# Kernel optimization log

Hardware: AMD Instinct MI355X
Metric: run time of the kernel (lower is better)

## Reference

```python
import jax, jax.numpy as jnp
from jax import lax
import numpy as np

D_MODEL = 1024
BATCH = 32
SEQ = 2048
DEPTH = 2
DEC_BATCH = 4
DEC_SEQ = 4096

GRID_W = 64
ATTN_HEADS = 8
ATTN_HEAD_DIM = 64
ATTN_WIDTH = ATTN_HEADS * ATTN_HEAD_DIM
WIN_ROWS = 8
WIN_COLS = 16
QBLK_COLS = 16
KBLK_COLS = QBLK_COLS + WIN_COLS
N_CBLK = GRID_W // QBLK_COLS
SSM_HEADS = 8
SSM_HEAD_DIM = 64
SSM_WIDTH = SSM_HEADS * SSM_HEAD_DIM
SSM_GROUPS = 2
SSM_STATE = 128
CONV_W = 5
CONV_DIM = SSM_WIDTH + 2 * SSM_GROUPS * SSM_STATE
CHUNK = 128
D_MIX = ATTN_WIDTH + SSM_WIDTH
D_IN_PROJ = 3 * ATTN_WIDTH + SSM_WIDTH + CONV_DIM + 2 * SSM_HEADS
SPLITS = [ATTN_WIDTH, 2 * ATTN_WIDTH, 3 * ATTN_WIDTH, 3 * ATTN_WIDTH + SSM_WIDTH,
          3 * ATTN_WIDTH + SSM_WIDTH + CONV_DIM]
D_FF = 2816
ALPHA = (2 * DEPTH) ** 0.25
BETA = (8 * DEPTH) ** -0.25
LN_EPS = 1e-5
RMS_EPS = 1e-6


def layer_norm(x, g, b):
    x32 = x.astype(jnp.float32)
    mu = jnp.mean(x32, axis=-1, keepdims=True)
    xc = x32 - mu
    var = jnp.mean(xc * xc, axis=-1, keepdims=True)
    y = xc * lax.rsqrt(var + LN_EPS) * g.astype(jnp.float32) + b.astype(jnp.float32)
    return y.astype(x.dtype)


def rms_norm(x, g):
    x32 = x.astype(jnp.float32)
    y = x32 * lax.rsqrt(jnp.mean(x32 * x32, axis=-1, keepdims=True) + RMS_EPS)
    return y * g.astype(jnp.float32)


def swiglu_ffn(x, w_gate, w_up, w_down):
    return (jax.nn.silu(x @ w_gate) * (x @ w_up)) @ w_down


def neighbourhood_attention(q, k, v, rpb):
    bsz, t, h, dh = q.shape
    rows = t // GRID_W
    kr = min(WIN_ROWS, rows)
    qcol = np.arange(GRID_W).reshape(N_CBLK, QBLK_COLS)
    kstart = np.clip(np.arange(N_CBLK) * QBLK_COLS - WIN_COLS // 2, 0, GRID_W - KBLK_COLS)
    kcol = kstart[:, None] + np.arange(KBLK_COLS)
    cstart = np.clip(qcol - WIN_COLS // 2, 0, GRID_W - WIN_COLS)
    col_valid = (kcol[:, None, :] >= cstart[:, :, None]) & (kcol[:, None, :] < cstart[:, :, None] + WIN_COLS)
    col_off = np.clip(kcol[:, None, :] - qcol[:, :, None] + WIN_COLS - 1, 0, 2 * WIN_COLS - 2)
    rpb_cols = jnp.where(col_valid, rpb[:, :, col_off].astype(jnp.float32), -jnp.inf)

    qg = q.reshape(bsz, rows, N_CBLK, QBLK_COLS, h, dh)
    kg_cols = k.reshape(bsz, rows, GRID_W, h, dh)[:, :, kcol]
    vg_cols = v.reshape(bsz, rows, GRID_W, h, dh)[:, :, kcol]

    def row_block(r):
        rs = jnp.clip(r - kr // 2, 0, rows - kr)
        k_blk = lax.dynamic_slice_in_dim(kg_cols, rs, kr, axis=1)
        v_blk = lax.dynamic_slice_in_dim(vg_cols, rs, kr, axis=1)
        q_blk = lax.dynamic_index_in_dim(qg, r, axis=1, keepdims=False)
        row_off = rs + jnp.arange(kr) - r + (WIN_ROWS - 1)
        bias = jnp.take(rpb_cols, row_off, axis=1).transpose(0, 2, 3, 1, 4)
        s = jnp.einsum('bjqhd,brjkhd->bhjqrk', q_blk, k_blk).astype(jnp.float32) + bias[None]
        p = jax.nn.softmax(s.reshape(s.shape[:4] + (kr * KBLK_COLS,)), axis=-1).reshape(s.shape)
        o = jnp.einsum('bhjqrk,brjkhd->bjqhd', p.astype(v.dtype), v_blk)
        return o.reshape(bsz, GRID_W, h, dh)

    out = lax.map(row_block, jnp.arange(rows))
    return jnp.moveaxis(out, 0, 1).reshape(bsz, t, h * dh)


def ssd_chunked(x, dt, a, b_mat, c_mat):
    bsz, t, h, p = x.shape
    g, n = b_mat.shape[2], b_mat.shape[3]
    e = h // g
    nc = t // CHUNK
    xd = (x.astype(jnp.float32) * dt[..., None]).reshape(bsz, nc, CHUNK, g, e, p)
    la = (dt * a).reshape(bsz, nc, CHUNK, g, e).transpose(0, 3, 4, 1, 2)
    a_cum = jnp.cumsum(la, axis=-1)
    bc = b_mat.astype(jnp.float32).reshape(bsz, nc, CHUNK, g, n)
    cc = c_mat.astype(jnp.float32).reshape(bsz, nc, CHUNK, g, n)
    cb = jnp.einsum('bclgn,bcsgn->bgcls', cc, bc)
    seg = a_cum[..., :, None] - a_cum[..., None, :]
    causal = np.tril(np.ones((CHUNK, CHUNK), dtype=bool))
    decay = jnp.exp(jnp.where(causal, seg, -jnp.inf))
    y_diag = jnp.einsum('bgcls,bgecls,bcsgep->bclgep', cb, decay, xd)
    decay_states = jnp.exp(a_cum[..., -1:] - a_cum)
    states = jnp.einsum('bclgn,bgecl,bclgep->bcgepn', bc, decay_states, xd)
    chunk_decay = jnp.exp(a_cum[..., -1])

    def step(hstate, inp):
        st, dec = inp
        return hstate * dec[..., None, None] + st, hstate

    _, prev = lax.scan(step, jnp.zeros_like(states[:, 0]),
                       (jnp.moveaxis(states, 1, 0), jnp.moveaxis(chunk_decay, 3, 0)))
    prev = jnp.moveaxis(prev, 0, 1)
    y_off = jnp.einsum('bclgn,bcgepn,bgecl->bclgep', cc, prev, jnp.exp(a_cum))
    return (y_diag + y_off).reshape(bsz, t, h, p)


def dwconv_centred(u, w, b):
    c = u.shape[-1]
    out = lax.conv_general_dilated(u, w[:, None, :].astype(u.dtype), window_strides=(1,),
                                   padding=[(CONV_W // 2, CONV_W // 2)],
                                   dimension_numbers=('NWC', 'WIO', 'NWC'), feature_group_count=c)
    return out + b


def ssd_mixer(z, xbc, dt_raw, conv_w, conv_b, dt_bias, a_log, d_skip, norm_g):
    bsz, t = z.shape[:2]
    xbc = jax.nn.silu(dwconv_centred(xbc, conv_w, conv_b))
    xs = xbc[..., :SSM_WIDTH].reshape(bsz, t, SSM_HEADS, SSM_HEAD_DIM)
    bm = xbc[..., SSM_WIDTH:SSM_WIDTH + SSM_GROUPS * SSM_STATE].reshape(bsz, t, SSM_GROUPS, SSM_STATE)
    cm = xbc[..., SSM_WIDTH + SSM_GROUPS * SSM_STATE:].reshape(bsz, t, SSM_GROUPS, SSM_STATE)
    dt = jax.nn.softplus(dt_raw.astype(jnp.float32).reshape(bsz, t, 2, SSM_HEADS) + dt_bias.astype(jnp.float32))
    a = -jnp.exp(a_log.astype(jnp.float32))
    y_f = ssd_chunked(xs, dt[:, :, 0], a[0], bm, cm)
    y_b = ssd_chunked(xs[:, ::-1], dt[:, ::-1, 1], a[1], bm[:, ::-1], cm[:, ::-1])[:, ::-1]
    y = y_f + y_b + d_skip.astype(jnp.float32)[:, None] * xs.astype(jnp.float32)
    y = y.reshape(bsz, t, SSM_WIDTH)
    return rms_norm(y * jax.nn.silu(z.astype(jnp.float32)), norm_g).astype(z.dtype)


def hybrid_mixer(x, w_in, conv_w, conv_b, dt_bias, a_log, d_skip, ssm_norm_g, attn_norm_g, rpb, w_out):
    bsz, t, _ = x.shape
    proj = x @ w_in
    q, k, v, z, xbc, dt_raw = jnp.split(proj, SPLITS, axis=-1)
    q = q.reshape(bsz, t, ATTN_HEADS, ATTN_HEAD_DIM) * (ATTN_HEAD_DIM ** -0.5)
    k = k.reshape(bsz, t, ATTN_HEADS, ATTN_HEAD_DIM)
    v = v.reshape(bsz, t, ATTN_HEADS, ATTN_HEAD_DIM)
    attn = rms_norm(neighbourhood_attention(q, k, v, rpb), attn_norm_g).astype(x.dtype)
    ssm = ssd_mixer(z, xbc, dt_raw, conv_w, conv_b, dt_bias, a_log, d_skip, ssm_norm_g)
    return jnp.concatenate([attn, ssm], axis=-1) @ w_out


def setup_inputs(seed: int = 0) -> dict:
    key = jax.random.key(seed)
    ks = jax.random.split(key, 26)
    nrm = lambda k, shape, s: jax.random.normal(k, shape, jnp.float32) * s
    dt0 = jnp.exp(jax.random.uniform(ks[10], (DEPTH, 2, SSM_HEADS), jnp.float32,
                                     minval=float(np.log(1e-3)), maxval=float(np.log(1e-1))))
    return {
        "x_prompt": nrm(ks[0], (BATCH, SEQ, D_MODEL), 1.0),
        "x_sample": nrm(ks[1], (DEC_BATCH, DEC_SEQ, D_MODEL), 1.0),
        "ffn1_w_gate": nrm(ks[2], (DEPTH, D_MODEL, D_FF), D_MODEL ** -0.5),
        "ffn1_w_up": nrm(ks[3], (DEPTH, D_MODEL, D_FF), D_MODEL ** -0.5),
        "ffn1_w_down": nrm(ks[4], (DEPTH, D_FF, D_MODEL), BETA * D_FF ** -0.5),
        "ln1_g": 1.0 + nrm(ks[5], (DEPTH, D_MODEL), 0.02),
        "ln1_b": nrm(ks[6], (DEPTH, D_MODEL), 0.02),
        "w_in": nrm(ks[7], (DEPTH, D_MODEL, D_IN_PROJ), D_MODEL ** -0.5),
        "conv_w": nrm(ks[8], (DEPTH, CONV_W, CONV_DIM), CONV_W ** -0.5),
        "conv_b": nrm(ks[9], (DEPTH, CONV_DIM), 0.01),
        "dt_bias": dt0 + jnp.log(-jnp.expm1(-dt0)),
        "a_log": jnp.log(jax.random.uniform(ks[11], (DEPTH, 2, SSM_HEADS), jnp.float32, minval=1.0, maxval=16.0)),
        "d_skip": 1.0 + nrm(ks[12], (DEPTH, SSM_HEADS), 0.02),
        "ssm_norm_g": 1.0 + nrm(ks[13], (DEPTH, SSM_WIDTH), 0.02),
        "attn_norm_g": 1.0 + nrm(ks[14], (DEPTH, ATTN_WIDTH), 0.02),
        "rpb": nrm(ks[15], (DEPTH, ATTN_HEADS, 2 * WIN_ROWS - 1, 2 * WIN_COLS - 1), 0.1),
        "w_out": nrm(ks[16], (DEPTH, D_MIX, D_MODEL), BETA * D_MIX ** -0.5),
        "ln2_g": 1.0 + nrm(ks[17], (DEPTH, D_MODEL), 0.02),
        "ln2_b": nrm(ks[18], (DEPTH, D_MODEL), 0.02),
        "ffn2_w_gate": nrm(ks[19], (DEPTH, D_MODEL, D_FF), D_MODEL ** -0.5),
        "ffn2_w_up": nrm(ks[20], (DEPTH, D_MODEL, D_FF), D_MODEL ** -0.5),
        "ffn2_w_down": nrm(ks[21], (DEPTH, D_FF, D_MODEL), BETA * D_FF ** -0.5),
        "ln3_g": 1.0 + nrm(ks[22], (DEPTH, D_MODEL), 0.02),
        "ln3_b": nrm(ks[23], (DEPTH, D_MODEL), 0.02),
    }


def reference(x_prompt, x_sample, ffn1_w_gate, ffn1_w_up, ffn1_w_down, ln1_g, ln1_b, w_in, conv_w, conv_b,
              dt_bias, a_log, d_skip, ssm_norm_g, attn_norm_g, rpb, w_out, ln2_g, ln2_b,
              ffn2_w_gate, ffn2_w_up, ffn2_w_down, ln3_g, ln3_b):
    def trunk(x):
        for l in range(DEPTH):
            x = layer_norm(ALPHA * x + 0.5 * swiglu_ffn(x, ffn1_w_gate[l], ffn1_w_up[l], ffn1_w_down[l]),
                           ln1_g[l], ln1_b[l])
            mix = hybrid_mixer(x, w_in[l], conv_w[l], conv_b[l], dt_bias[l], a_log[l], d_skip[l],
                               ssm_norm_g[l], attn_norm_g[l], rpb[l], w_out[l])
            x = layer_norm(ALPHA * x + mix, ln2_g[l], ln2_b[l])
            x = layer_norm(ALPHA * x + 0.5 * swiglu_ffn(x, ffn2_w_gate[l], ffn2_w_up[l], ffn2_w_down[l]),
                           ln3_g[l], ln3_b[l])
        return x

    y_prompt = trunk(x_prompt)
    y_sample = trunk(x_sample)
    return (y_prompt, y_sample)
```

## Files before the change

### kernel.hip

```cpp
#include <hip/hip_runtime.h>
#include <hip/hip_cooperative_groups.h>
#include <cstdio>
#include <cstdint>
namespace cg = cooperative_groups;
namespace pg8 {
#define PG8_LAS __attribute__((address_space(3)))
typedef unsigned short bf16_t;
typedef short bf16x8 __attribute__((ext_vector_type(8)));
typedef float f32x4 __attribute__((ext_vector_type(4)));
typedef unsigned u32x4 __attribute__((ext_vector_type(4)));
constexpr int BM = 256, BK = 64, HALF = 128, HTB = HALF * BK * 2  , STAGE_BYTES = 8 * HTB, NXCD = 8, WGM = 8;

__host__ __device__ __forceinline__ int lds_byte(int r, int c) { const int st = (r >> 4) * 2 + (c >> 5), rr = r & 15, cc = c & 31, ob = rr * 64 + cc * 2; return st * 1024 + (ob ^ (((ob >> 9) & 1) << 5)); }
__host__ __device__ __forceinline__ void stage_rc(int b, int& R, int& C) { const int st = b / 1024, sb = b % 1024, swz = sb ^ (((sb >> 9) & 1) << 5); R = (st >> 1) * 16 + swz / 64; C = (st & 1) * 32 + (swz % 64) / 2; }
__host__ __device__ __forceinline__ int perm32(int rho) { const int n = rho >> 4, i = rho & 15; return 8 * (i >> 2) + 4 * n + (i & 3); }

struct Unit { int pm, pn; };
struct Gemm { const bf16_t* A; const bf16_t* Bt; int M, N, K; };

struct StaticOrder {
    int nM, nN, nwg, G, c;
    __host__ __device__ void init(int M, int N, int G_, int c_) { nM = M / BM; nN = N / BM; nwg = nM * nN; G = G_; c = c_; }
    __host__ __device__ bool next(int i, Unit& u) const {
        const long L = (long)i * G + c; if (L >= nwg) return false;
        int wgid = (int)L; { const int q = nwg / NXCD, r = nwg % NXCD, xcd = wgid % NXCD, off = wgid / NXCD; wgid = (xcd < r ? xcd * (q + 1) : r * (q + 1) + (xcd - r) * q) + off; }
        const int nig = WGM * nN, gid = wgid / nig, fm = gid * WGM, gsz = (nM - fm) < WGM ? (nM - fm) : WGM;
        u.pm = fm + ((wgid % nig) % gsz); u.pn = (wgid % nig) / gsz; return true;
    }
    __device__ __forceinline__ void a_ready(const Unit&) const {}
    __device__ __forceinline__ void done(const Unit&) const {}
};

typedef float f32x2e __attribute__((ext_vector_type(2)));
typedef __bf16 bf16x2e __attribute__((ext_vector_type(2)));
__device__ __forceinline__ unsigned pkbf(float a, float b) { f32x2e v = {a, b}; bf16x2e r = __builtin_convertvector(v, bf16x2e); return __builtin_bit_cast(unsigned, r); }
__device__ __forceinline__ float silu_f(float g) { return g * __builtin_amdgcn_rcpf(1.f + __builtin_amdgcn_exp2f(-1.4426950408889634f * g)); }
constexpr float ALPHA_F = 1.4142135623730951f;
constexpr int MPROMPT = 65536;

struct EpiSwiGLU {
    static constexpr bool PERM = true, AFTER_DRAIN = false, MID = false;
    bf16_t* H; int ldh;
    __device__ __forceinline__ void operator()(const f32x4 (&acc)[2][2][4][2], const Unit& u, int wr, int wc, int fr, int fq) const {
        const int row0 = u.pm * BM + wr * 64 + fr, col0 = u.pn * HALF + wc * 32 + 8 * fq;
#pragma unroll
        for (int ai = 0; ai < 2; ++ai)
#pragma unroll
            for (int m = 0; m < 4; ++m) {
                bf16_t* p = H + (size_t)(row0 + ai * HALF + m * 16) * ldh + col0;
                const f32x4 g0 = acc[ai][0][m][0], g1 = acc[ai][0][m][1], u0 = acc[ai][1][m][0], u1 = acc[ai][1][m][1];
                u32x4 w;
                w.x = pkbf(silu_f(g0[0]) * u0[0], silu_f(g0[1]) * u0[1]); w.y = pkbf(silu_f(g0[2]) * u0[2], silu_f(g0[3]) * u0[3]);
                w.z = pkbf(silu_f(g1[0]) * u1[0], silu_f(g1[1]) * u1[1]); w.w = pkbf(silu_f(g1[2]) * u1[2], silu_f(g1[3]) * u1[3]);
                *(u32x4*)p = w;
            }
    }
};
struct EpiResid {
    static constexpr bool PERM = false, AFTER_DRAIN = false, MID = false;
    const float* r0; const float* r1; float* out; float scale;
    __device__ __forceinline__ void operator()(const f32x4 (&acc)[2][2][4][2], const Unit& u, int wr, int wc, int fr, int fq) const {
        const float* rbase = (u.pm * BM < MPROMPT) ? r0 : r1;
#pragma unroll
        for (int ai = 0; ai < 2; ++ai)
#pragma unroll
            for (int m = 0; m < 4; ++m) {
                const size_t roff = (size_t)(u.pm * BM + ai * HALF + wr * 64 + m * 16 + fr) * 1024;
#pragma unroll
                for (int bj = 0; bj < 2; ++bj)
#pragma unroll
                    for (int n = 0; n < 2; ++n) {
                        const int c = u.pn * BM + bj * HALF + wc * 32 + n * 16 + 4 * fq;
                        const f32x4 b = *(const f32x4*)(rbase + roff + c);
                        *(f32x4*)(out + roff + c) = b * ALPHA_F + acc[ai][bj][m][n] * scale;
                    }
            }
    }
};
struct EpiResidMix {
    static constexpr bool PERM = false, AFTER_DRAIN = false, MID = true;
    float* out; const float* ssq;
    __device__ __forceinline__ void mid(f32x4 (&acc)[2][2][4][2], const Unit& u, int wr, int wc, int fr, int fq) const {
#pragma unroll
        for (int ai = 0; ai < 2; ++ai)
#pragma unroll
            for (int m = 0; m < 4; ++m) { const int r = u.pm * BM + ai * HALF + wr * 64 + m * 16 + fr;
                const float f = sqrtf((ssq[81920 + r] * (1.f / 512.f) + 1e-6f) / (ssq[r] * (1.f / 512.f) + 1e-6f));
#pragma unroll
                for (int bj = 0; bj < 2; ++bj)
#pragma unroll
                    for (int n = 0; n < 2; ++n) acc[ai][bj][m][n] = acc[ai][bj][m][n] * f; }
    }
    __device__ __forceinline__ void operator()(const f32x4 (&acc)[2][2][4][2], const Unit& u, int wr, int wc, int fr, int fq) const {
#pragma unroll
        for (int ai = 0; ai < 2; ++ai)
#pragma unroll
            for (int m = 0; m < 4; ++m) { const int r = u.pm * BM + ai * HALF + wr * 64 + m * 16 + fr; const size_t roff = (size_t)r * 1024;
                const float f = 1.f / sqrtf(ssq[81920 + r] * (1.f / 512.f) + 1e-6f);
#pragma unroll
                for (int bj = 0; bj < 2; ++bj)
#pragma unroll
                    for (int n = 0; n < 2; ++n) { const int c = u.pn * BM + bj * HALF + wc * 32 + n * 16 + 4 * fq;
                        const f32x4 b = *(const f32x4*)(out + roff + c);
                        *(f32x4*)(out + roff + c) = b * ALPHA_F + acc[ai][bj][m][n] * f; } }
    }
};
struct EpiProj {
    static constexpr bool PERM = true, AFTER_DRAIN = false, MID = false;
    bf16_t* QKV; bf16_t* Z; bf16_t* XBC; float* DT;
    __device__ __forceinline__ void operator()(const f32x4 (&acc)[2][2][4][2], const Unit& u, int wr, int wc, int fr, int fq) const {
        const int row0 = u.pm * BM + wr * 64 + fr, pn = u.pn;
        if (pn == 12) {
            if (wc == 0 && fq < 2) {
#pragma unroll
                for (int ai = 0; ai < 2; ++ai)
#pragma unroll
                    for (int m = 0; m < 4; ++m) { float* p = DT + (size_t)(row0 + ai * HALF + m * 16) * 16 + 8 * fq;
                        *(f32x4*)p = acc[ai][0][m][0]; *(f32x4*)(p + 4) = acc[ai][0][m][1]; }
            }
            return;
        }
        bf16_t* base; int ldc, colt; float sc = 1.f;
        if (pn < 6) { base = QKV; ldc = 1536; colt = pn * 256; if (pn < 2) sc = 0.125f * 1.4426950408889634f; }
        else if (pn < 8) { base = Z; ldc = 512; colt = (pn - 6) * 256; }
        else { base = XBC; ldc = 1024; colt = (pn - 8) * 256; }
        const int col0 = colt + wc * 32 + 8 * fq;
#pragma unroll
        for (int ai = 0; ai < 2; ++ai)
#pragma unroll
            for (int m = 0; m < 4; ++m) { bf16_t* rowp = base + (size_t)(row0 + ai * HALF + m * 16) * ldc + col0;
#pragma unroll
                for (int bj = 0; bj < 2; ++bj) { const f32x4 v0 = acc[ai][bj][m][0] * sc, v1 = acc[ai][bj][m][1] * sc;
                    u32x4 w; w.x = pkbf(v0[0], v0[1]); w.y = pkbf(v0[2], v0[3]); w.z = pkbf(v1[0], v1[1]); w.w = pkbf(v1[2], v1[3]);
                    *(u32x4*)(rowp + bj * HALF) = w; } }
    }
};

template <class Epi, class Sched, bool ALIGN_EPI = false, bool SP2 = false>
__device__ __forceinline__ void gemm_phase(PG8_LAS unsigned char* lds, const Gemm g, const Sched& S, const Epi& E) {
    int tid_ = threadIdx.x; asm volatile("" : "+v"(tid_));
    const int tid = tid_, wid = __builtin_amdgcn_readfirstlane(tid >> 6), lane = tid & 63, wr = wid >> 2, wc = wid & 3, fr = lane & 15, fq = lane >> 4;
    const int K = g.K, nt = K / BK;
    unsigned voffA[2], voffB[2];
#pragma unroll
    for (int i = 0; i < 2; ++i) { int R, C; stage_rc(tid * 16 + i * 8192, R, C); const int Rb = Epi::PERM ? ((R & ~31) + perm32(R & 31)) : R;
        voffA[i] = (unsigned)(R * K + C) * 2u; voffB[i] = (unsigned)(Rb * K + C) * 2u; }
    const size_t kstep = (size_t)(BK * 2);
    const size_t hstep = (size_t)HALF * K * 2;
    const size_t tstep = 2 * hstep;
    const unsigned ldsw = (unsigned)wid * 1024u;
    const int aoff = lds_byte(wr * 64 + fr, fq * 8), boff = lds_byte(wc * 32 + fr, fq * 8);
#define PG8_SA(b, h) (((b) * 2 + (h)) * HTB)
#define PG8_SB(b, h) ((4 + (b) * 2 + (h)) * HTB)
#define PG8_STAGE(bufoff, gbase, voff) do { _Pragma("unroll") for (int _i = 0; _i < 2; ++_i) \
        __builtin_amdgcn_global_load_lds((const unsigned*)((const char*)(gbase) + (voff)[_i]), (PG8_LAS unsigned*)(lds + (bufoff) + ldsw + _i * 8192), 16, 0, 0); } while (0)
#define PG8_LDA(dst, b, h) do { _Pragma("unroll") for (int m = 0; m < 4; ++m) _Pragma("unroll") for (int k = 0; k < 2; ++k) dst[m][k] = *(const PG8_LAS bf16x8*)(lds + PG8_SA(b, h) + aoff + m * 2048 + k * 1024); } while (0)
#define PG8_LDB(dst, b, h) do { _Pragma("unroll") for (int n = 0; n < 2; ++n) _Pragma("unroll") for (int k = 0; k < 2; ++k) dst[n][k] = *(const PG8_LAS bf16x8*)(lds + PG8_SB(b, h) + boff + n * 2048 + k * 1024); } while (0)
#define PG8_MMA(ai, bj, At, Bt) do { __builtin_amdgcn_s_setprio(1); _Pragma("unroll") for (int m = 0; m < 4; ++m) _Pragma("unroll") for (int n = 0; n < 2; ++n) _Pragma("unroll") for (int k = 0; k < 2; ++k) \
        acc[ai][bj][m][n] = __builtin_amdgcn_mfma_f32_16x16x32_bf16(Bt[n][k], At[m][k], acc[ai][bj][m][n], 0, 0, 0); __builtin_amdgcn_s_setprio(0); } while (0)
// ... 106 lines not shown
constexpr float LN_EPS = 1e-5f, RMS_EPS = 1e-6f;
constexpr size_t MiB = 1u << 20;
constexpr size_t WS_W = 1 * MiB, W_LAYER = 42 * MiB;
constexpr size_t OW_GU1 = 0, OW_D1 = 11534336, OW_IN = 17301504, OW_OUT = 24117248, OW_GU2 = 26214400, OW_D2 = 37748736;
constexpr size_t WS_XB = 85 * MiB, WS_R = 245 * MiB, WS_QKV = WS_R, WS_Z = WS_R + 240 * MiB, WS_RAW = WS_R + 320 * MiB, WS_H = WS_R;
constexpr size_t WS_Y = 725 * MiB;
constexpr size_t WS_XT = 725 * MiB, WS_BT = 805 * MiB, WS_BTOK = 845 * MiB, WS_CTOK = 885 * MiB;
constexpr size_t WS_CUM = 925 * MiB, WS_DTA = 930 * MiB, WS_WST = 935 * MiB;
constexpr size_t WS_DT = 940 * MiB, WS_SSQ = 945 * MiB, WS_TB = 946 * MiB, WS_END = 948 * MiB;
constexpr size_t WS_PREV = WS_RAW;
constexpr int LDS_BYTES = 155648;

#define LDS_WAIT() asm volatile("s_waitcnt lgkmcnt(0)" ::: "memory")
__device__ __forceinline__ float bf_lo(unsigned u) { return __uint_as_float(u << 16); }
__device__ __forceinline__ float bf_hi(unsigned u) { return __uint_as_float(u & 0xffff0000u); }
__device__ __forceinline__ float bf2f(bf16 v) { return __uint_as_float(((unsigned)v) << 16); }
__device__ __forceinline__ bf16 f2bf(float f) { return (bf16)(pkbf(f, 0.f) & 0xffffu); }
__device__ __forceinline__ float wave_sum(float v) {
#pragma unroll
    for (int o = 1; o < 64; o <<= 1) v += __shfl_xor(v, o);
    return v;
}
__device__ __forceinline__ float wave_max(float v) {
#pragma unroll
    for (int o = 1; o < 64; o <<= 1) v = fmaxf(v, __shfl_xor(v, o));
    return v;
}

struct Params { const float* in[24]; float* out; unsigned char* ws; };
__device__ __forceinline__ unsigned long long karg_u64(int i) { int j = i; asm volatile("" : "+s"(j)); const __attribute__((address_space(4))) unsigned long long* ka = (const __attribute__((address_space(4))) unsigned long long*)__builtin_amdgcn_kernarg_segment_ptr(); return ka[j]; }
#define KIN(i) ((const float*)karg_u64(i))
#define KOUT() ((float*)karg_u64(24))
#define KWS() ((unsigned char*)karg_u64(25))

__device__ __forceinline__ void tr_item(const float* W, int ldw, int ncols, bf16* WT, int Kdst, int k0, int n0, int drow, LAS float* scr, int lane) {
    int n = n0 + (lane & 31); n = n < ncols ? n : ncols - 1;
#pragma unroll 8
    for (int i = 0; i < 32; ++i) { const int kk = 2 * i + (lane >> 5); scr[kk * 33 + (lane & 31)] = W[(size_t)(k0 + kk) * ldw + n]; }
    LDS_WAIT(); asm volatile("" ::: "memory");
    const int c = lane & 7;
#pragma unroll
    for (int j = 0; j < 4; ++j) { const int nn = (lane >> 3) + 8 * j; const LAS float* s = scr + (8 * c) * 33 + nn;
        u32x4 o; o.x = pkbf(s[0 * 33], s[1 * 33]); o.y = pkbf(s[2 * 33], s[3 * 33]); o.z = pkbf(s[4 * 33], s[5 * 33]); o.w = pkbf(s[6 * 33], s[7 * 33]);
        *(u32x4*)(WT + (size_t)(drow + nn) * Kdst + k0 + 8 * c) = o; }
    LDS_WAIT(); asm volatile("" ::: "memory");
}
constexpr int IT_GU = 16 * 88, IT_D = 44 * 32, IT_IN = 16 * 97, IT_OUT = 16 * 32, IT_LAYER = 6 * IT_GU + IT_IN + IT_OUT;
__device__ __forceinline__ void prologue_item(unsigned char* wsb, int it, LAS float* scr, int lane) {
    const int l = it / IT_LAYER; int r = it % IT_LAYER;
    unsigned char* wl = wsb + WS_W + (size_t)l * W_LAYER;
    if (r < 2 * IT_GU) { const int up = r >= IT_GU; r -= up * IT_GU; const int kb = r / 88, nb = r % 88, n0 = 32 * nb;
        tr_item(KIN(up ? 3 : 2) + (size_t)l * D * FF, FF, FF, (bf16*)(wl + OW_GU1), D, 64 * kb, n0, 256 * (n0 >> 7) + (n0 & 127) + 128 * up, scr, lane); return; }
    r -= 2 * IT_GU;
    if (r < IT_D) { const int kb = r / 32, nb = r % 32; tr_item(KIN(4) + (size_t)l * FF * D, D, D, (bf16*)(wl + OW_D1), FF, 64 * kb, 32 * nb, 32 * nb, scr, lane); return; }
    r -= IT_D;
    if (r < IT_IN) { const int kb = r / 97, nb = r % 97; tr_item(KIN(7) + (size_t)l * D * NPROJ, NPROJ, NPROJ, (bf16*)(wl + OW_IN), D, 64 * kb, 32 * nb, 32 * nb, scr, lane); return; }
    r -= IT_IN;
    if (r < IT_OUT) { const int kb = r / 32, nb = r % 32; tr_item(KIN(16) + (size_t)l * D * D, D, D, (bf16*)(wl + OW_OUT), D, 64 * kb, 32 * nb, 32 * nb, scr, lane); return; }
    r -= IT_OUT;
    if (r < 2 * IT_GU) { const int up = r >= IT_GU; r -= up * IT_GU; const int kb = r / 88, nb = r % 88, n0 = 32 * nb;
        tr_item(KIN(up ? 20 : 19) + (size_t)l * D * FF, FF, FF, (bf16*)(wl + OW_GU2), D, 64 * kb, n0, 256 * (n0 >> 7) + (n0 & 127) + 128 * up, scr, lane); return; }
    r -= 2 * IT_GU;
    { const int kb = r / 32, nb = r % 32; tr_item(KIN(21) + (size_t)l * FF * D, D, D, (bf16*)(wl + OW_D2), FF, 64 * kb, 32 * nb, 32 * nb, scr, lane); }
}
__device__ __forceinline__ void row_to_bf16(const float* xrow, bf16* orow, int lane) {
    const f32x4* xr = (const f32x4*)xrow + lane; u32x2* o8 = (u32x2*)orow + lane;
#pragma unroll
    for (int j = 0; j < 4; ++j) { const f32x4 v = xr[64 * j]; u32x2 w; w.x = pkbf(v[0], v[1]); w.y = pkbf(v[2], v[3]); o8[64 * j] = w; }
}
__device__ __forceinline__ void ln_row(float* xrow, bf16* orow, const float* g, const float* b, int lane) {
    f32x4* xr = (f32x4*)xrow + lane; f32x4 v[4]; float s = 0.f;
#pragma unroll
    for (int j = 0; j < 4; ++j) { v[j] = xr[64 * j]; s += (v[j][0] + v[j][1]) + (v[j][2] + v[j][3]); }
    const float mean = wave_sum(s) * (1.f / D); float s2 = 0.f;
#pragma unroll
    for (int j = 0; j < 4; ++j) { v[j] = v[j] - mean; s2 += (v[j][0] * v[j][0] + v[j][1] * v[j][1]) + (v[j][2] * v[j][2] + v[j][3] * v[j][3]); }
    const float rstd = 1.f / sqrtf(wave_sum(s2) * (1.f / D) + LN_EPS);
    u32x2* o8 = (u32x2*)orow + lane;
#pragma unroll
    for (int j = 0; j < 4; ++j) { const f32x4 gv = ((const f32x4*)g)[lane + 64 * j], bv = ((const f32x4*)b)[lane + 64 * j];
        const f32x4 o = v[j] * rstd * gv + bv; xr[64 * j] = o; u32x2 w; w.x = pkbf(o[0], o[1]); w.y = pkbf(o[2], o[3]); o8[64 * j] = w; }
}

__device__ __forceinline__ void seq_of_row(int m, int& s0, int& T) { if (m < MPROMPT) { s0 = m & ~2047; T = 2048; } else { s0 = MPROMPT + ((m - MPROMPT) & ~4095); T = 4096; } }
__device__ __forceinline__ void conv8(const bf16* raw, int m, int tl, int T, int c0, const float* cw, const float* cb, float (&o)[8]) {
    const f32x4 b0 = *(const f32x4*)(cb + c0), b1 = *(const f32x4*)(cb + c0 + 4);
    float a[8] = {b0[0], b0[1], b0[2], b0[3], b1[0], b1[1], b1[2], b1[3]};
#pragma unroll
    for (int j = 0; j < 5; ++j) { const int tt = tl + j - 2;
        if (tt >= 0 && tt < T) { const u32x4 v = *(const u32x4*)(raw + (size_t)(m + j - 2) * 1024 + c0);
            const f32x4 w0 = *(const f32x4*)(cw + j * 1024 + c0), w1 = *(const f32x4*)(cw + j * 1024 + c0 + 4);
            a[0] += bf_lo(v.x) * w0[0]; a[1] += bf_hi(v.x) * w0[1]; a[2] += bf_lo(v.y) * w0[2]; a[3] += bf_hi(v.y) * w0[3];
            a[4] += bf_lo(v.z) * w1[0]; a[5] += bf_hi(v.z) * w1[1]; a[6] += bf_lo(v.w) * w1[2]; a[7] += bf_hi(v.w) * w1[3]; } }
#pragma unroll
    for (int e = 0; e < 8; ++e) o[e] = silu_f(a[e]);
}
__device__ __forceinline__ float softplus_f(float x) { return x > 20.f ? x : log1pf(expf(x)); }

constexpr int SCAN_DIR_F = 10368;
__device__ __forceinline__ void scan_naive_unit(int b, int h, const bf16* raw, const float* DT, float* Y, const float* cw, const float* cb, const float* dt_bias, const float* a_log, const float* d_skip, LAS float* L, int tid, int wave, int lane) {
    int s0, T; if (b < 32) { s0 = b * 2048; T = 2048; } else { s0 = MPROMPT + (b - 32) * 4096; T = 4096; }
    const int g = h >> 2, dir = wave >> 2, pb = wave & 3, p = pb * 16 + (lane & 15), nq = lane >> 4;
    const float a = -expf(a_log[dir * 8 + h]), dskip = d_skip[h], dtb = dt_bias[dir * 8 + h];
    float s[32];
#pragma unroll
    for (int k = 0; k < 32; ++k) s[k] = 0.f;
    LAS float* Lw = L + dir * SCAN_DIR_F;
    const int nblk = T >> 5;
    for (int blk = 0; blk < nblk; ++blk) {
        __syncthreads();
        const int tbase = dir == 0 ? 32 * blk : T - 32 * (blk + 1);
        { const int r_ = tid & 255, tok = r_ >> 3, part = r_ & 7, tl = tbase + tok, m = s0 + tl; float o[8];
          conv8(raw, m, tl, T, 512 + 128 * g + 16 * part, cw, cb, o);
#pragma unroll
          for (int e = 0; e < 8; ++e) Lw[tok * 128 + 16 * part + e] = o[e];
          conv8(raw, m, tl, T, 512 + 128 * g + 16 * part + 8, cw, cb, o);
#pragma unroll
          for (int e = 0; e < 8; ++e) Lw[tok * 128 + 16 * part + 8 + e] = o[e];
          conv8(raw, m, tl, T, 768 + 128 * g + 16 * part, cw, cb, o);
#pragma unroll
          for (int e = 0; e < 8; ++e) Lw[4096 + tok * 128 + 16 * part + e] = o[e];
          conv8(raw, m, tl, T, 768 + 128 * g + 16 * part + 8, cw, cb, o);
#pragma unroll
          for (int e = 0; e < 8; ++e) Lw[4096 + tok * 128 + 16 * part + 8 + e] = o[e];
          conv8(raw, m, tl, T, h * 64 + 8 * part, cw, cb, o);
#pragma unroll
          for (int e = 0; e < 8; ++e) Lw[8192 + tok * 64 + 8 * part + e] = o[e];
          if (part == 0) { const float dtv = softplus_f(DT[(size_t)m * 16 + dir * 8 + h] + dtb); Lw[10240 + tok] = dtv; Lw[10272 + tok] = expf(dtv * a); }
        }
        __syncthreads();
        for (int i = 0; i < 32; ++i) {
            const int ti = dir == 0 ? i : 31 - i;
            const float d = Lw[10272 + ti], dtv = Lw[10240 + ti], xv = Lw[8192 + ti * 64 + p], xdt = xv * dtv;
            float y = 0.f;
#pragma unroll
            for (int k4 = 0; k4 < 8; ++k4) { const f32x4 bv = *(const LAS f32x4*)(Lw + ti * 128 + 32 * nq + 4 * k4), cv = *(const LAS f32x4*)(Lw + 4096 + ti * 128 + 32 * nq + 4 * k4);
#pragma unroll
                for (int e = 0; e < 4; ++e) { s[4 * k4 + e] = s[4 * k4 + e] * d + xdt * bv[e]; y += s[4 * k4 + e] * cv[e]; } }
            y += __shfl_xor(y, 16); y += __shfl_xor(y, 32);
            if (nq == 0) atomicAdd(Y + (size_t)(s0 + tbase + ti) * 512 + h * 64 + p, y + (dir == 0 ? dskip * xv : 0.f));
        }
    }
}

__device__ __forceinline__ void attn_naive_unit(int m, int wave, int lane, const bf16* QKV, const float* rpb, const float* gattn, bf16* MIX, LAS float* Ps, volatile LAS float* exch, int parity) {
    const int h = wave; int s0, T; seq_of_row(m, s0, T);
    const int tl = m - s0, r = tl >> 6, qc = tl & 63, rows = T >> 6;
    const int cstart = min(max(qc - 8, 0), 48), rs = min(max(r - 4, 0), rows - 8);
    float q[64];
    { const bf16* qp = QKV + (size_t)m * 1536 + h * 64;
#pragma unroll
      for (int i = 0; i < 8; ++i) { const u32x4 v = *(const u32x4*)(qp + 8 * i); q[8 * i] = bf_lo(v.x); q[8 * i + 1] = bf_hi(v.x); q[8 * i + 2] = bf_lo(v.y); q[8 * i + 3] = bf_hi(v.y);
          q[8 * i + 4] = bf_lo(v.z); q[8 * i + 5] = bf_hi(v.z); q[8 * i + 6] = bf_lo(v.w); q[8 * i + 7] = bf_hi(v.w); } }
    float sc[2];
#pragma unroll
    for (int k2 = 0; k2 < 2; ++k2) { const int kk = lane + 64 * k2, kri = kk >> 4, kci = kk & 15; const int kt = s0 + (rs + kri) * 64 + cstart + kci;
        const bf16* kp = QKV + (size_t)kt * 1536 + 512 + h * 64; float d = 0.f;
#pragma unroll
        for (int i = 0; i < 8; ++i) { const u32x4 v = *(const u32x4*)(kp + 8 * i);
            d += q[8 * i] * bf_lo(v.x) + q[8 * i + 1] * bf_hi(v.x) + q[8 * i + 2] * bf_lo(v.y) + q[8 * i + 3] * bf_hi(v.y) + q[8 * i + 4] * bf_lo(v.z) + q[8 * i + 5] * bf_hi(v.z) + q[8 * i + 6] * bf_lo(v.w) + q[8 * i + 7] * bf_hi(v.w); }
        sc[k2] = d + rpb[h * 465 + (rs + kri - r + 7) * 31 + (cstart + kci - qc + 15)]; }
    const float mx = wave_max(fmaxf(sc[0], sc[1]));
    const float p0 = __expf(sc[0] - mx), p1 = __expf(sc[1] - mx);
    const float inv = 1.f / wave_sum(p0 + p1);
    Ps[lane] = p0 * inv; Ps[lane + 64] = p1 * inv;
    LDS_WAIT(); asm volatile("" ::: "memory");
// ... 185 lines not shown
    for (int lbi = 0; lbi < 2; ++lbi) { const int lb = 2 * half + lbi, l = 32 * lb + r;
        const float Af_l = cumf[l], Sb_l = cumb[l];
        bf16x8v cf[8];
#pragma unroll
        for (int kk = 0; kk < 8; ++kk) cf[kk] = *(const LAS bf16x8v*)(lds + S3_CM + l * TPITCH + 32 * kk + 16 * hh);
        f32x16 yacc[2];
#pragma unroll
        for (int pb = 0; pb < 2; ++pb)
#pragma unroll
            for (int i = 0; i < 16; ++i) yacc[pb][i] = 0.f;
#pragma unroll
        for (int sb = 0; sb < 4; ++sb) {
            f32x16 cbt;
#pragma unroll
            for (int i = 0; i < 16; ++i) cbt[i] = 0.f;
#pragma unroll
            for (int kk = 0; kk < 8; ++kk) { const bf16x8v bmf = *(const LAS bf16x8v*)(lds + S3_BM + (32 * sb + r) * TPITCH + 32 * kk + 16 * hh); cbt = MFMA32(bmf, cf[kk], cbt); }
#pragma unroll
            for (int q = 0; q < 4; ++q) { const int sbase = 32 * sb + 8 * q + 4 * hh;
                const f32x4 af = *(const LAS f32x4*)(cumf + sbase), sbv = *(const LAS f32x4*)(cumb + sbase), df = *(const LAS f32x4*)(dtf + sbase), db = *(const LAS f32x4*)(dtb + sbase);
#pragma unroll
                for (int e = 0; e < 4; ++e) { const int sidx = sbase + e;
                    const float fw = sidx <= l ? __builtin_amdgcn_exp2f(Af_l - af[e]) * df[e] : 0.f;
                    const float bw = sidx >= l ? __builtin_amdgcn_exp2f(Sb_l - sbv[e]) * db[e] : 0.f;
                    cbt[4 * q + e] = cbt[4 * q + e] * (fw + bw) + (sidx == l ? dskip : 0.f); } }
#pragma unroll
            for (int ks = 0; ks < 2; ++ks) {
                u32x4 gw_; gw_.x = pkbf(cbt[8 * ks], cbt[8 * ks + 1]); gw_.y = pkbf(cbt[8 * ks + 2], cbt[8 * ks + 3]); gw_.z = pkbf(cbt[8 * ks + 4], cbt[8 * ks + 5]); gw_.w = pkbf(cbt[8 * ks + 6], cbt[8 * ks + 7]);
                const bf16x8v gf = __builtin_bit_cast(bf16x8v, gw_);
#pragma unroll
                for (int pb = 0; pb < 2; ++pb) { const LAS unsigned char* xa = lds + S3_XT + (64 * hl + 32 * pb + r) * TPITCH + 2 * (32 * sb + 16 * ks + 4 * hh);
                    const s16x4v lo = *(const LAS s16x4v*)xa, hi = *(const LAS s16x4v*)(xa + 16);
                    yacc[pb] = MFMA32(__builtin_shufflevector(lo, hi, 0, 1, 2, 3, 4, 5, 6, 7), gf, yacc[pb]); } }
        }
#pragma unroll
        for (int dir = 0; dir < 2; ++dir) { const float el = __builtin_amdgcn_exp2f(dir == 0 ? Af_l : Sb_l);
#pragma unroll
            for (int pb = 0; pb < 2; ++pb) { f32x16 ua;
#pragma unroll
                for (int i = 0; i < 16; ++i) ua[i] = 0.f;
                const bf16* pp = PREV + (((size_t)ck * 8 + h) * 2 + dir) * 8192 + (32 * pb + r) * 128 + 8 * hh;
#pragma unroll
                for (int kk = 0; kk < 8; ++kk) { const bf16x8v pf = *(const bf16x8v*)(pp + 16 * kk); ua = MFMA32(pf, cf[kk], ua); }
                yacc[pb] = yacc[pb] + ua * el; } }
        const size_t mrow = (size_t)(m0 + l); float ssq = 0.f;
#pragma unroll
        for (int pb = 0; pb < 2; ++pb)
#pragma unroll
            for (int q = 0; q < 4; ++q) { const int pc = h * 64 + 32 * pb + 8 * q + 4 * hh; const u32x2 zv = *(const u32x2*)(Zb + mrow * 512 + pc); const f32x4 gv = *(const f32x4*)(gssm + pc);
                const float v0 = yacc[pb][4 * q] * silu_f(bf_lo(zv.x)), v1 = yacc[pb][4 * q + 1] * silu_f(bf_hi(zv.x)), v2 = yacc[pb][4 * q + 2] * silu_f(bf_lo(zv.y)), v3 = yacc[pb][4 * q + 3] * silu_f(bf_hi(zv.y));
                ssq += (v0 * v0 + v1 * v1) + (v2 * v2 + v3 * v3);
                u32x2 w; w.x = pkbf(v0 * gv[0], v1 * gv[1]); w.y = pkbf(v2 * gv[2], v3 * gv[3]); *(u32x2*)(MIX + mrow * 1024 + 512 + pc) = w; }
        ssq += __shfl_xor(ssq, 32);
        if (hh == 0) atomicAdd(SSQS + mrow, ssq);
    }
}

__device__ __forceinline__ void gate_norm_row(int m, int lane, const float* Y, const bf16* Z, const float* g, bf16* MIX) {
    const f32x4 y0 = *(const f32x4*)(Y + (size_t)m * 512 + 8 * lane), y1 = *(const f32x4*)(Y + (size_t)m * 512 + 8 * lane + 4);
    const u32x4 zv = *(const u32x4*)(Z + (size_t)m * 512 + 8 * lane);
    float v[8] = {y0[0] * silu_f(bf_lo(zv.x)), y0[1] * silu_f(bf_hi(zv.x)), y0[2] * silu_f(bf_lo(zv.y)), y0[3] * silu_f(bf_hi(zv.y)),
                  y1[0] * silu_f(bf_lo(zv.z)), y1[1] * silu_f(bf_hi(zv.z)), y1[2] * silu_f(bf_lo(zv.w)), y1[3] * silu_f(bf_hi(zv.w))};
    float ss = 0.f;
#pragma unroll
    for (int e = 0; e < 8; ++e) ss += v[e] * v[e];
    const float scl = 1.f / sqrtf(wave_sum(ss) * (1.f / 512.f) + RMS_EPS);
    const f32x4 g0 = *(const f32x4*)(g + 8 * lane), g1 = *(const f32x4*)(g + 8 * lane + 4);
    u32x4 w; w.x = pkbf(v[0] * scl * g0[0], v[1] * scl * g0[1]); w.y = pkbf(v[2] * scl * g0[2], v[3] * scl * g0[3]);
    w.z = pkbf(v[4] * scl * g1[0], v[5] * scl * g1[1]); w.w = pkbf(v[6] * scl * g1[2], v[7] * scl * g1[3]);
    *(u32x4*)(MIX + (size_t)m * 1024 + 512 + 8 * lane) = w;
}

#define FRESH_IDS() int tid = threadIdx.x; asm volatile("" : "+v"(tid)); int G = gridDim.x, bx = blockIdx.x; asm volatile("" : "+s"(G), "+s"(bx)); \
    const int lane = tid & 63, wave = __builtin_amdgcn_readfirstlane(tid >> 6), gw = bx * NWAVES + wave, NGW = G * NWAVES; (void)gw; (void)lane; (void)NGW; \
    unsigned char* ws = KWS(); float* out = KOUT(); (void)out; \
    bf16* XB = (bf16*)(ws + WS_XB); bf16* Hb = (bf16*)(ws + WS_H); bf16* QKV = (bf16*)(ws + WS_QKV); bf16* Zb = (bf16*)(ws + WS_Z); bf16* RAW = (bf16*)(ws + WS_RAW); \
    float* Yb = (float*)(ws + WS_Y); float* DTb = (float*)(ws + WS_DT); (void)XB; (void)Hb; (void)QKV; (void)Zb; (void)RAW; (void)Yb; (void)DTb
template <int l> __device__ __forceinline__ void layer_body(LAS unsigned char* lds) {
    cg::grid_group grid = cg::this_grid();
        { FRESH_IDS(); pg8::Gemm g{XB, (const bf16*)(ws + WS_W + (size_t)l * W_LAYER + OW_GU1), M, NGU, D}; pg8::StaticOrder S; S.init(M, NGU, (int)gridDim.x, (int)blockIdx.x); pg8::EpiSwiGLU E{Hb, FF};
          pg8::gemm_phase<pg8::EpiSwiGLU, pg8::StaticOrder, true, true>(lds, g, S, E); }
        grid.sync();
        { FRESH_IDS(); pg8::Gemm g{Hb, (const bf16*)(ws + WS_W + (size_t)l * W_LAYER + OW_D1), M, D, FF}; pg8::StaticOrder S; S.init(M, D, (int)gridDim.x, (int)blockIdx.x);
          pg8::EpiResid E{l == 0 ? KIN(0) : out, l == 0 ? KIN(1) - (size_t)MPROMPT * D : out, out, 0.5f};
          pg8::gemm_phase<pg8::EpiResid, pg8::StaticOrder, true, true>(lds, g, S, E); }
        grid.sync();
        { FRESH_IDS(); const float* g_ = KIN(5) + l * D; const float* b_ = KIN(6) + l * D;
          for (int m = gw; m < M; m += NGW) ln_row(out + (size_t)m * D, XB + (size_t)m * D, g_, b_, lane);
          const f32x4 z4 = {0.f, 0.f, 0.f, 0.f};
          f32x4* sz = (f32x4*)(ws + WS_SSQ); for (int i = bx * NT + tid; i < 2 * M / 4; i += G * NT) sz[i] = z4; }
        grid.sync();
        { FRESH_IDS(); pg8::Gemm g{XB, (const bf16*)(ws + WS_W + (size_t)l * W_LAYER + OW_IN), M, NIN, D}; pg8::StaticOrder S; S.init(M, NIN, (int)gridDim.x, (int)blockIdx.x); pg8::EpiProj E{QKV, Zb, RAW, DTb};
          pg8::gemm_phase<pg8::EpiProj, pg8::StaticOrder, true, true>(lds, g, S, E); }
        grid.sync();
        { FRESH_IDS();
          for (int it = bx; it < 640 * 8; it += G)
              conv_item(it, RAW, DTb, KIN(8) + (size_t)l * 5 * 1024, KIN(9) + l * 1024, KIN(10) + l * 16, KIN(11) + l * 16, (bf16*)(ws + WS_XT), (bf16*)(ws + WS_BT), (bf16*)(ws + WS_BTOK), (bf16*)(ws + WS_CTOK),
                        (float*)(ws + WS_CUM), (float*)(ws + WS_DTA), (float*)(ws + WS_WST), lds, tid, wave, lane);
          { const int per = (5120 + G - 1) / G; const int u0 = bx * per, u1 = min(u0 + per, 5120);
            for (int u = u0; u < u1; ++u) attn_fast_unit(u, QKV, (const float*)(ws + WS_TB) + (size_t)l * 8 * 4 * 15 * 512, KIN(14) + l * 512, XB, (float*)(ws + WS_SSQ), lds, tid, wave, lane); } }
        grid.sync();
        { FRESH_IDS();
          for (int i = 0; i < 3; ++i) { int u = bx + i * G; if (G == 256 && i == 2) u = (bx >= 64 && bx < 128) ? 512 + bx - 64 : 576; if (u >= 576) break;
              s12_unit(u, (const bf16*)(ws + WS_XT), (const bf16*)(ws + WS_BT), (const float*)(ws + WS_CUM), (const float*)(ws + WS_WST), (bf16*)(ws + WS_PREV), wave, lane); } }
        grid.sync();
        { FRESH_IDS();
          for (int u = bx; u < 1280; u += G)
              s3_unit(u, (const bf16*)(ws + WS_XT), (const bf16*)(ws + WS_BTOK), (const bf16*)(ws + WS_CTOK), (const float*)(ws + WS_CUM), (const float*)(ws + WS_DTA), (const bf16*)(ws + WS_PREV), Zb,
                      KIN(12) + l * 8, KIN(13) + l * 512, XB, (float*)(ws + WS_SSQ) + M, lds, tid, wave, lane); }
        grid.sync();
        { FRESH_IDS(); const float* ssq = (const float*)(ws + WS_SSQ);
          for (int m = gw; m < M; m += NGW) { const float sa = 1.f / sqrtf(ssq[m] * (1.f / 512.f) + RMS_EPS), ss = 1.f / sqrtf(ssq[M + m] * (1.f / 512.f) + RMS_EPS);
              u32x4* rowp = (u32x4*)(XB + (size_t)m * 1024) + lane;
#pragma unroll
              for (int hf = 0; hf < 2; ++hf) { const float f = hf ? ss : sa; u32x4 v = rowp[64 * hf];
                  v.x = pkbf(bf_lo(v.x) * f, bf_hi(v.x) * f); v.y = pkbf(bf_lo(v.y) * f, bf_hi(v.y) * f); v.z = pkbf(bf_lo(v.z) * f, bf_hi(v.z) * f); v.w = pkbf(bf_lo(v.w) * f, bf_hi(v.w) * f); rowp[64 * hf] = v; } } }
        grid.sync();
        { FRESH_IDS(); pg8::Gemm g{XB, (const bf16*)(ws + WS_W + (size_t)l * W_LAYER + OW_OUT), M, D, D}; pg8::StaticOrder S; S.init(M, D, (int)gridDim.x, (int)blockIdx.x); pg8::EpiResid E{out, out, out, 1.0f};
          pg8::gemm_phase<pg8::EpiResid, pg8::StaticOrder, true, true>(lds, g, S, E); }
        grid.sync();
        { FRESH_IDS(); const float* g_ = KIN(17) + l * D; const float* b_ = KIN(18) + l * D;
          for (int m = gw; m < M; m += NGW) ln_row(out + (size_t)m * D, XB + (size_t)m * D, g_, b_, lane); }
        grid.sync();
        { FRESH_IDS(); pg8::Gemm g{XB, (const bf16*)(ws + WS_W + (size_t)l * W_LAYER + OW_GU2), M, NGU, D}; pg8::StaticOrder S; S.init(M, NGU, (int)gridDim.x, (int)blockIdx.x); pg8::EpiSwiGLU E{Hb, FF};
          pg8::gemm_phase<pg8::EpiSwiGLU, pg8::StaticOrder, true, true>(lds, g, S, E); }
        grid.sync();
        { FRESH_IDS(); pg8::Gemm g{Hb, (const bf16*)(ws + WS_W + (size_t)l * W_LAYER + OW_D2), M, D, FF}; pg8::StaticOrder S; S.init(M, D, (int)gridDim.x, (int)blockIdx.x); pg8::EpiResid E{out, out, out, 0.5f};
          pg8::gemm_phase<pg8::EpiResid, pg8::StaticOrder, true, true>(lds, g, S, E); }
        grid.sync();
        { FRESH_IDS(); const float* g_ = KIN(22) + l * D; const float* b_ = KIN(23) + l * D;
          for (int m = gw; m < M; m += NGW) ln_row(out + (size_t)m * D, XB + (size_t)m * D, g_, b_, lane); }
        if (l == 0) grid.sync();
}

__global__ void __launch_bounds__(NT, 2) fwd_mega(Params P) {
    extern __shared__ __attribute__((aligned(16))) unsigned char lds_raw[];
    LAS unsigned char* lds = (LAS unsigned char*)lds_raw;
    cg::grid_group grid = cg::this_grid();
    { FRESH_IDS(); LAS float* scr = (LAS float*)(lds + wave * 16384);
      for (int it = gw; it < 2 * IT_LAYER; it += NGW) prologue_item(ws, it, scr, lane);
      { float* TBw = (float*)(ws + WS_TB);
        for (int i = bx * NT + tid; i < 2 * 8 * 4 * 15 * 512; i += G * NT) { const int kc = i & 31, q = (i >> 5) & 15; int t = i >> 9; const int ro = t % 15; t /= 15; const int j = t & 3; t >>= 2; const int h = t & 7, l = t >> 3;
            const int kstart = j == 0 ? 0 : (j == 1 ? 8 : (j == 2 ? 24 : 32)), qcol = 16 * j + q, kcol = kstart + kc, cst = min(max(qcol - 8, 0), 48);
            const bool valid = kcol >= cst && kcol < cst + 16;
            TBw[i] = valid ? 1.4426950408889634f * KIN(15)[((l * 8 + h) * 15 + ro) * 31 + (kcol - qcol + 15)] : -INFINITY; } }
      for (int m = gw; m < M; m += NGW) { const float* src = m < MPROMPT ? KIN(0) + (size_t)m * D : KIN(1) + (size_t)(m - MPROMPT) * D; row_to_bf16(src, XB + (size_t)m * D, lane); } }
    grid.sync();

    layer_body<0>(lds);
    layer_body<1>(lds);
}

extern "C" void kernel_launch(void* const* d_in, const int* in_sizes, int n_in, void* d_out, int out_size, void* d_ws, size_t ws_size, hipStream_t stream) {
    static int grid_blocks = 0;
    if (grid_blocks == 0) {
        if (n_in != 24 || out_size != M * D || ws_size < WS_END) { fprintf(stderr, "kernel_launch: unexpected shapes (n_in %d out %d ws %zu)\n", n_in, out_size, ws_size); grid_blocks = -1; return; }
        int dev = 0, cus = 0, per_cu = 0;
        (void)hipGetDevice(&dev); (void)hipDeviceGetAttribute(&cus, hipDeviceAttributeMultiprocessorCount, dev);
        if (hipFuncSetAttribute((const void*)fwd_mega, hipFuncAttributeMaxDynamicSharedMemorySize, LDS_BYTES) != hipSuccess) { fprintf(stderr, "kernel_launch: hipFuncSetAttribute failed\n"); grid_blocks = -1; return; }
        if (hipOccupancyMaxActiveBlocksPerMultiprocessor(&per_cu, (const void*)fwd_mega, NT, LDS_BYTES) != hipSuccess || per_cu < 1) { fprintf(stderr, "kernel_launch: occupancy query gave %d\n", per_cu); per_cu = 1; }
        (void)hipGetLastError();
        grid_blocks = cus * per_cu;
    }
    if (grid_blocks < 0) return;
    Params p{};
    for (int i = 0; i < 24; ++i) p.in[i] = (const float*)d_in[i];
    p.out = (float*)d_out; p.ws = (unsigned char*)d_ws;
    void* args[] = {&p};
    hipError_t e = hipLaunchCooperativeKernel((const void*)fwd_mega, dim3(grid_blocks), dim3(NT), args, LDS_BYTES, stream);
    if (e != hipSuccess) fprintf(stderr, "cooperative launch failed: %s (grid %d)\n", hipGetErrorString(e), grid_blocks);
}
```

Baseline: 10.76 ms.

## Keep residual stream in bf16 and fuse residual update into bf16 buffer

The fp32 residual stream in the output buffer is replaced by a bf16 residual kept in XB. GEMM epilogues do an in-place bf16 residual add, and layer norms read and write bf16 in place, writing fp32 only at the final layer. The mixer output is staged in the output buffer reinterpreted as bf16. This is meant to halve residual read/write traffic per row, at the cost of extra bf16 rounding in the residual path. A MIXREP macro is also added to repeat the mixer phase for profiling.

```diff
diff --git a/kernel.hip b/kernel.hip
--- a/kernel.hip
+++ b/kernel.hip
@@ -75,6 +75,25 @@
                         *(f32x4*)(out + roff + c) = b * ALPHA_F + acc[ai][bj][m][n] * scale;
                     }
             }
+    }
+};
+struct EpiResidBf {
+    static constexpr bool PERM = true, AFTER_DRAIN = false, MID = false;
+    bf16_t* X; float scale;
+    __device__ __forceinline__ void operator()(const f32x4 (&acc)[2][2][4][2], const Unit& u, int wr, int wc, int fr, int fq) const {
+        const int row0 = u.pm * BM + wr * 64 + fr, col0 = u.pn * BM + wc * 32 + 8 * fq;
+#pragma unroll
+        for (int ai = 0; ai < 2; ++ai)
+#pragma unroll
+            for (int m = 0; m < 4; ++m) { bf16_t* rowp = X + (size_t)(row0 + ai * HALF + m * 16) * 1024 + col0;
+#pragma unroll
+                for (int bj = 0; bj < 2; ++bj) { const u32x4 xv = *(const u32x4*)(rowp + bj * HALF); const f32x4 a0 = acc[ai][bj][m][0] * scale, a1 = acc[ai][bj][m][1] * scale;
+                    u32x4 w;
+                    w.x = pkbf(__uint_as_float(xv.x << 16) * ALPHA_F + a0[0], __uint_as_float(xv.x & 0xffff0000u) * ALPHA_F + a0[1]);
+                    w.y = pkbf(__uint_as_float(xv.y << 16) * ALPHA_F + a0[2], __uint_as_float(xv.y & 0xffff0000u) * ALPHA_F + a0[3]);
+                    w.z = pkbf(__uint_as_float(xv.z << 16) * ALPHA_F + a1[0], __uint_as_float(xv.z & 0xffff0000u) * ALPHA_F + a1[1]);
+                    w.w = pkbf(__uint_as_float(xv.w << 16) * ALPHA_F + a1[2], __uint_as_float(xv.w & 0xffff0000u) * ALPHA_F + a1[3]);
+                    *(u32x4*)(rowp + bj * HALF) = w; } }
     }
 };
 struct EpiResidMix {
@@ -347,6 +366,24 @@
         const f32x4 o = v[j] * rstd * gv + bv; xr[64 * j] = o; u32x2 w; w.x = pkbf(o[0], o[1]); w.y = pkbf(o[2], o[3]); o8[64 * j] = w; }
 }
 
+__device__ __forceinline__ void ln_row_bf(bf16* xrow, float* fout, const float* g, const float* b, int lane) {
+    u32x4* xr = (u32x4*)xrow + lane; float v[16]; float s = 0.f;
+#pragma unroll
+    for (int j = 0; j < 2; ++j) { const u32x4 t = xr[64 * j]; v[8 * j] = bf_lo(t.x); v[8 * j + 1] = bf_hi(t.x); v[8 * j + 2] = bf_lo(t.y); v[8 * j + 3] = bf_hi(t.y); v[8 * j + 4] = bf_lo(t.z); v[8 * j + 5] = bf_hi(t.z); v[8 * j + 6] = bf_lo(t.w); v[8 * j + 7] = bf_hi(t.w); }
+#pragma unroll
+    for (int e = 0; e < 16; ++e) s += v[e];
+    const float mean = wave_sum(s) * (1.f / D); float s2 = 0.f;
+#pragma unroll
+    for (int e = 0; e < 16; ++e) { v[e] -= mean; s2 += v[e] * v[e]; }
+    const float rstd = 1.f / sqrtf(wave_sum(s2) * (1.f / D) + LN_EPS);
+#pragma unroll
+    for (int j = 0; j < 2; ++j) { const int c = 512 * j + 8 * lane; const f32x4 g0 = *(const f32x4*)(g + c), g1 = *(const f32x4*)(g + c + 4), b0 = *(const f32x4*)(b + c), b1 = *(const f32x4*)(b + c + 4);
+        const f32x4 o0 = {v[8 * j] * rstd * g0[0] + b0[0], v[8 * j + 1] * rstd * g0[1] + b0[1], v[8 * j + 2] * rstd * g0[2] + b0[2], v[8 * j + 3] * rstd * g0[3] + b0[3]};
+        const f32x4 o1 = {v[8 * j + 4] * rstd * g1[0] + b1[0], v[8 * j + 5] * rstd * g1[1] + b1[1], v[8 * j + 6] * rstd * g1[2] + b1[2], v[8 * j + 7] * rstd * g1[3] + b1[3]};
+        if (fout) { *(f32x4*)(fout + c) = o0; *(f32x4*)(fout + c + 4) = o1; }
+        else { u32x4 w; w.x = pkbf(o0[0], o0[1]); w.y = pkbf(o0[2], o0[3]); w.z = pkbf(o1[0], o1[1]); w.w = pkbf(o1[2], o1[3]); xr[64 * j] = w; } }
+}
+
 __device__ __forceinline__ void seq_of_row(int m, int& s0, int& T) { if (m < MPROMPT) { s0 = m & ~2047; T = 2048; } else { s0 = MPROMPT + ((m - MPROMPT) & ~4095); T = 4096; } }
 __device__ __forceinline__ void conv8(const bf16* raw, int m, int tl, int T, int c0, const float* cw, const float* cb, float (&o)[8]) {
     const f32x4 b0 = *(const f32x4*)(cb + c0), b1 = *(const f32x4*)(cb + c0 + 4);
@@ -698,23 +735,28 @@
           pg8::gemm_phase<pg8::EpiSwiGLU, pg8::StaticOrder, true, true>(lds, g, S, E); }
         grid.sync();
         { FRESH_IDS(); pg8::Gemm g{Hb, (const bf16*)(ws + WS_W + (size_t)l * W_LAYER + OW_D1), M, D, FF}; pg8::StaticOrder S; S.init(M, D, (int)gridDim.x, (int)blockIdx.x);
-          pg8::EpiResid E{l == 0 ? KIN(0) : out, l == 0 ? KIN(1) - (size_t)MPROMPT * D : out, out, 0.5f};
-          pg8::gemm_phase<pg8::EpiResid, pg8::StaticOrder, true, true>(lds, g, S, E); }
+          pg8::EpiResidBf E{XB, 0.5f};
+          pg8::gemm_phase<pg8::EpiResidBf, pg8::StaticOrder, true, true>(lds, g, S, E); }
         grid.sync();
         { FRESH_IDS(); const float* g_ = KIN(5) + l * D; const float* b_ = KIN(6) + l * D;
-          for (int m = gw; m < M; m += NGW) ln_row(out + (size_t)m * D, XB + (size_t)m * D, g_, b_, lane);
+          for (int m = gw; m < M; m += NGW) ln_row_bf(XB + (size_t)m * D, nullptr, g_, b_, lane);
           const f32x4 z4 = {0.f, 0.f, 0.f, 0.f};
           f32x4* sz = (f32x4*)(ws + WS_SSQ); for (int i = bx * NT + tid; i < 2 * M / 4; i += G * NT) sz[i] = z4; }
         grid.sync();
         { FRESH_IDS(); pg8::Gemm g{XB, (const bf16*)(ws + WS_W + (size_t)l * W_LAYER + OW_IN), M, NIN, D}; pg8::StaticOrder S; S.init(M, NIN, (int)gridDim.x, (int)blockIdx.x); pg8::EpiProj E{QKV, Zb, RAW, DTb};
           pg8::gemm_phase<pg8::EpiProj, pg8::StaticOrder, true, true>(lds, g, S, E); }
         grid.sync();
+#ifndef MIXREP
+#define MIXREP 1
+#endif
+        for (int rep = 0; rep < MIXREP; ++rep) {
+        if (rep > 0) { { FRESH_IDS(); const f32x4 z4 = {0.f, 0.f, 0.f, 0.f}; f32x4* sz = (f32x4*)(ws + WS_SSQ); for (int i = bx * NT + tid; i < 2 * M / 4; i += G * NT) sz[i] = z4; } grid.sync(); }
         { FRESH_IDS();
           for (int it = bx; it < 640 * 8; it += G)
               conv_item(it, RAW, DTb, KIN(8) + (size_t)l * 5 * 1024, KIN(9) + l * 1024, KIN(10) + l * 16, KIN(11) + l * 16, (bf16*)(ws + WS_XT), (bf16*)(ws + WS_BT), (bf16*)(ws + WS_BTOK), (bf16*)(ws + WS_CTOK),
                         (float*)(ws + WS_CUM), (float*)(ws + WS_DTA), (float*)(ws + WS_WST), lds, tid, wave, lane);
           { const int per = (5120 + G - 1) / G; const int u0 = bx * per, u1 = min(u0 + per, 5120);
-            for (int u = u0; u < u1; ++u) attn_fast_unit(u, QKV, (const float*)(ws + WS_TB) + (size_t)l * 8 * 4 * 15 * 512, KIN(14) + l * 512, XB, (float*)(ws + WS_SSQ), lds, tid, wave, lane); } }
+            for (int u = u0; u < u1; ++u) attn_fast_unit(u, QKV, (const float*)(ws + WS_TB) + (size_t)l * 8 * 4 * 15 * 512, KIN(14) + l * 512, (bf16*)out, (float*)(ws + WS_SSQ), lds, tid, wave, lane); } }
         grid.sync();
         { FRESH_IDS();
           for (int i = 0; i < 3; ++i) { int u = bx + i * G; if (G == 256 && i == 2) u = (bx >= 64 && bx < 128) ? 512 + bx - 64 : 576; if (u >= 576) break;
@@ -723,29 +765,30 @@
         { FRESH_IDS();
           for (int u = bx; u < 1280; u += G)
               s3_unit(u, (const bf16*)(ws + WS_XT), (const bf16*)(ws + WS_BTOK), (const bf16*)(ws + WS_CTOK), (const float*)(ws + WS_CUM), (const float*)(ws + WS_DTA), (const bf16*)(ws + WS_PREV), Zb,
-                      KIN(12) + l * 8, KIN(13) + l * 512, XB, (float*)(ws + WS_SSQ) + M, lds, tid, wave, lane); }
-        grid.sync();
+                      KIN(12) + l * 8, KIN(13) + l * 512, (bf16*)out, (float*)(ws + WS_SSQ) + M, lds, tid, wave, lane); }
+        grid.sync();
+        }
         { FRESH_IDS(); const float* ssq = (const float*)(ws + WS_SSQ);
           for (int m = gw; m < M; m += NGW) { const float sa = 1.f / sqrtf(ssq[m] * (1.f / 512.f) + RMS_EPS), ss = 1.f / sqrtf(ssq[M + m] * (1.f / 512.f) + RMS_EPS);
-              u32x4* rowp = (u32x4*)(XB + (size_t)m * 1024) + lane;
+              u32x4* rowp = (u32x4*)((bf16*)out + (size_t)m * 1024) + lane;
 #pragma unroll
               for (int hf = 0; hf < 2; ++hf) { const float f = hf ? ss : sa; u32x4 v = rowp[64 * hf];
                   v.x = pkbf(bf_lo(v.x) * f, bf_hi(v.x) * f); v.y = pkbf(bf_lo(v.y) * f, bf_hi(v.y) * f); v.z = pkbf(bf_lo(v.z) * f, bf_hi(v.z) * f); v.w = pkbf(bf_lo(v.w) * f, bf_hi(v.w) * f); rowp[64 * hf] = v; } } }
         grid.sync();
-        { FRESH_IDS(); pg8::Gemm g{XB, (const bf16*)(ws + WS_W + (size_t)l * W_LAYER + OW_OUT), M, D, D}; pg8::StaticOrder S; S.init(M, D, (int)gridDim.x, (int)blockIdx.x); pg8::EpiResid E{out, out, out, 1.0f};
-          pg8::gemm_phase<pg8::EpiResid, pg8::StaticOrder, true, true>(lds, g, S, E); }
+        { FRESH_IDS(); pg8::Gemm g{(const bf16*)out, (const bf16*)(ws + WS_W + (size_t)l * W_LAYER + OW_OUT), M, D, D}; pg8::StaticOrder S; S.init(M, D, (int)gridDim.x, (int)blockIdx.x); pg8::EpiResidBf E{XB, 1.0f};
+          pg8::gemm_phase<pg8::EpiResidBf, pg8::StaticOrder, true, true>(lds, g, S, E); }
         grid.sync();
         { FRESH_IDS(); const float* g_ = KIN(17) + l * D; const float* b_ = KIN(18) + l * D;
-          for (int m = gw; m < M; m += NGW) ln_row(out + (size_t)m * D, XB + (size_t)m * D, g_, b_, lane); }
+          for (int m = gw; m < M; m += NGW) ln_row_bf(XB + (size_t)m * D, nullptr, g_, b_, lane); }
         grid.sync();
         { FRESH_IDS(); pg8::Gemm g{XB, (const bf16*)(ws + WS_W + (size_t)l * W_LAYER + OW_GU2), M, NGU, D}; pg8::StaticOrder S; S.init(M, NGU, (int)gridDim.x, (int)blockIdx.x); pg8::EpiSwiGLU E{Hb, FF};
           pg8::gemm_phase<pg8::EpiSwiGLU, pg8::StaticOrder, true, true>(lds, g, S, E); }
         grid.sync();
-        { FRESH_IDS(); pg8::Gemm g{Hb, (const bf16*)(ws + WS_W + (size_t)l * W_LAYER + OW_D2), M, D, FF}; pg8::StaticOrder S; S.init(M, D, (int)gridDim.x, (int)blockIdx.x); pg8::EpiResid E{out, out, out, 0.5f};
-          pg8::gemm_phase<pg8::EpiResid, pg8::StaticOrder, true, true>(lds, g, S, E); }
+        { FRESH_IDS(); pg8::Gemm g{Hb, (const bf16*)(ws + WS_W + (size_t)l * W_LAYER + OW_D2), M, D, FF}; pg8::StaticOrder S; S.init(M, D, (int)gridDim.x, (int)blockIdx.x); pg8::EpiResidBf E{XB, 0.5f};
+          pg8::gemm_phase<pg8::EpiResidBf, pg8::StaticOrder, true, true>(lds, g, S, E); }
         grid.sync();
         { FRESH_IDS(); const float* g_ = KIN(22) + l * D; const float* b_ = KIN(23) + l * D;
-          for (int m = gw; m < M; m += NGW) ln_row(out + (size_t)m * D, XB + (size_t)m * D, g_, b_, lane); }
+          for (int m = gw; m < M; m += NGW) ln_row_bf(XB + (size_t)m * D, l == 1 ? out + (size_t)m * D : nullptr, g_, b_, lane); }
         if (l == 0) grid.sync();
 }
 
```

After: 9.885 ms. 8.1% less time.
